# Kernel tuning notes

Measured on AMD Instinct MI355X. Metric: run time of the kernel, lower is better.

## Reference

```python
"""One layer of a conditioned hybrid decoder trunk.

Layer l (sandwich norm + adaLN modulation from per-sequence vector c):
  mod = silu(c) @ W_ada + b_ada -> (shift1, scale1, gate1, shift2, scale2, gate2)
  h   = RMSNorm_pre(x) * (1 + scale1) + shift1
  [q_lat | kv_lat | k_rope | z | xBC | dt | gate_a | gate_b] = h @ W_in   (one combined projection)
  A   = MLA(q_lat, kv_lat, k_rope) @ W_oA          (multi-head latent attention, causal)
  Bo  = Mamba2_SSD(z, xBC, dt) @ W_oB              (grouped-head SSD, causal conv, chunked scan)
  mix = (sigmoid(gate_a) * A + sigmoid(gate_b) * Bo) @ W_out
  x   = x + gate1 * RMSNorm_post(mix)
  h2  = RMSNorm_pre2(x) * (1 + scale2) + shift2
  x   = x + gate2 * RMSNorm_post2(relu(h2 @ W1)^2 @ W2)

Inputs: x (BATCH, SEQ, D_MODEL) f32, c (BATCH, D_MODEL) f32, positions (BATCH, SEQ) int32,
plus per-layer parameters stacked on a leading DEPTH axis.
Output: (BATCH, SEQ, D_MODEL).
"""
import jax, jax.numpy as jnp
from jax import lax
import numpy as np

D_MODEL = 1024
BATCH = 16
SEQ = 4096
DEPTH = 1

MLA_HEADS = 8
QK_NOPE_DIM = 128
QK_ROPE_DIM = 64
V_HEAD_DIM = 128
Q_LORA_RANK = 256
KV_LORA_RANK = 256
ROPE_THETA = 10000.0
Q_BLOCK = 128
SSM_D_INNER = 2 * D_MODEL
SSM_HEAD_DIM = 64
SSM_HEADS = SSM_D_INNER // SSM_HEAD_DIM
SSM_GROUPS = 8
SSM_HEADS_PER_GROUP = SSM_HEADS // SSM_GROUPS
SSM_STATE = 128
CONV_WIDTH = 4
SSD_CHUNK = 128
CONV_CH = SSM_D_INNER + 2 * SSM_GROUPS * SSM_STATE
D_FF = 4 * D_MODEL
EPS = 1e-6
IN_SIZES = (Q_LORA_RANK, KV_LORA_RANK, QK_ROPE_DIM, SSM_D_INNER, CONV_CH, SSM_HEADS, D_MODEL, D_MODEL)
IN_COLS = Q_LORA_RANK + KV_LORA_RANK + QK_ROPE_DIM + SSM_D_INNER + CONV_CH + SSM_HEADS + 2 * D_MODEL


def rms_norm(x, g):
    xf = x.astype(jnp.float32)
    y = xf * lax.rsqrt(jnp.mean(xf * xf, axis=-1, keepdims=True) + EPS)
    return (y * g.astype(jnp.float32)).astype(x.dtype)


def split_cols(t, sizes):
    idx = [int(v) for v in np.cumsum(sizes)[:-1]]
    return jnp.split(t, idx, axis=-1)


def rope_tables(positions):
    half = QK_ROPE_DIM // 2
    inv = ROPE_THETA ** (-jnp.arange(half, dtype=jnp.float32) / half)
    ang = positions.astype(jnp.float32)[..., None] * inv
    return jnp.cos(ang), jnp.sin(ang)


def apply_rope(t, cos, sin):
    half = QK_ROPE_DIM // 2
    t1, t2 = t[..., :half], t[..., half:]
    return jnp.concatenate([t1 * cos - t2 * sin, t1 * sin + t2 * cos], axis=-1).astype(t.dtype)


def mla_attention(q_lat, kv_lat, k_rope, positions, g_q, g_kv, w_uq, w_ukv):
    """Causal MLA: low-rank compressed q and kv, decoupled shared rotary key."""
    B, S, _ = q_lat.shape
    q = (rms_norm(q_lat, g_q) @ w_uq).reshape(B, S, MLA_HEADS, QK_NOPE_DIM + QK_ROPE_DIM)
    q_nope, q_rope = q[..., :QK_NOPE_DIM], q[..., QK_NOPE_DIM:]
    kv = (rms_norm(kv_lat, g_kv) @ w_ukv).reshape(B, S, MLA_HEADS, QK_NOPE_DIM + V_HEAD_DIM)
    k_nope, v = kv[..., :QK_NOPE_DIM], kv[..., QK_NOPE_DIM:]
    cos, sin = rope_tables(positions)
    q_rope = apply_rope(q_rope, cos[:, :, None, :], sin[:, :, None, :])
    k_rope = apply_rope(k_rope, cos, sin)
    scale = (QK_NOPE_DIM + QK_ROPE_DIM) ** -0.5
    outs = []
    for i in range(S // Q_BLOCK):
        q0, q1 = i * Q_BLOCK, (i + 1) * Q_BLOCK
        s = (jnp.einsum('bqhd,bkhd->bhqk', q_nope[:, q0:q1], k_nope[:, :q1]).astype(jnp.float32)
             + jnp.einsum('bqhr,bkr->bhqk', q_rope[:, q0:q1], k_rope[:, :q1]).astype(jnp.float32)) * scale
        causal = jnp.arange(q1)[None, :] <= jnp.arange(q0, q1)[:, None]
        p = jax.nn.softmax(jnp.where(causal, s, -jnp.inf), axis=-1).astype(v.dtype)
        outs.append(jnp.einsum('bhqk,bkhd->bqhd', p, v[:, :q1]))
    return jnp.concatenate(outs, axis=1).reshape(B, S, MLA_HEADS * V_HEAD_DIM)


def causal_depthwise_conv(u, w, b):
    S = u.shape[1]
    up = jnp.pad(u, ((0, 0), (CONV_WIDTH - 1, 0), (0, 0)))
    out = b
    for k in range(CONV_WIDTH):
        out = out + up[:, k:k + S] * w[k]
    return out


def ssd_chunked(xh, dt, A, Bm, Cm):
    """Mamba-2 SSD, chunked form, zero initial state.
    xh (B,S,G,Hg,P), dt (B,S,G,Hg) f32, A (G,Hg) f32 negative, Bm/Cm (B,S,G,N)."""
    Bsz, S, G, Hg, P = xh.shape
    N = Bm.shape[-1]
    L = SSD_CHUNK
    nc = S // L
    xdt = (xh * dt[..., None]).reshape(Bsz, nc, L, G, Hg, P)
    a_cum = jnp.cumsum((dt * A).reshape(Bsz, nc, L, G, Hg), axis=2)
    Bc = Bm.reshape(Bsz, nc, L, G, N).astype(jnp.float32)
    Cc = Cm.reshape(Bsz, nc, L, G, N).astype(jnp.float32)
    seg = a_cum[:, :, :, None] - a_cum[:, :, None, :]
    tri = jnp.tril(jnp.ones((L, L), dtype=bool))[:, :, None, None]
    decay = jnp.exp(jnp.where(tri, seg, -jnp.inf))
    cb = jnp.einsum('bclgn,bcsgn->bclsg', Cc, Bc)
    y_diag = jnp.einsum('bclsg,bclsgh,bcsghp->bclghp', cb, decay, xdt)
    decay_to_end = jnp.exp(a_cum[:, :, -1:] - a_cum)
    states = jnp.einsum('bclgn,bclgh,bclghp->bcghpn', Bc, decay_to_end, xdt)
    chunk_decay = jnp.exp(a_cum[:, :, -1])

    def step(h, inp):
        s_c, d_c = inp
        return h * d_c[..., None, None] + s_c, h

    h0 = jnp.zeros((Bsz, G, Hg, P, N), dtype=states.dtype)
    _, h_prev = lax.scan(step, h0, (jnp.moveaxis(states, 1, 0), jnp.moveaxis(chunk_decay, 1, 0)))
    h_prev = jnp.moveaxis(h_prev, 0, 1)
    y_off = jnp.einsum('bclgn,bcghpn,bclgh->bclghp', Cc, h_prev, jnp.exp(a_cum))
    return (y_diag + y_off).reshape(Bsz, S, G, Hg, P)


def mamba2_mixer(z, xbc, dt_raw, conv_w, conv_b, dt_bias, a_log, d_skip, g_ssm_out):
    B, S, _ = z.shape
    xbc = jax.nn.silu(causal_depthwise_conv(xbc, conv_w, conv_b))
    xs, Bm, Cm = split_cols(xbc, (SSM_D_INNER, SSM_GROUPS * SSM_STATE, SSM_GROUPS * SSM_STATE))
    xh = xs.reshape(B, S, SSM_GROUPS, SSM_HEADS_PER_GROUP, SSM_HEAD_DIM)
    Bm = Bm.reshape(B, S, SSM_GROUPS, SSM_STATE)
    Cm = Cm.reshape(B, S, SSM_GROUPS, SSM_STATE)
    dt = jax.nn.softplus(dt_raw.astype(jnp.float32).reshape(B, S, SSM_GROUPS, SSM_HEADS_PER_GROUP)
                         + dt_bias.astype(jnp.float32).reshape(SSM_GROUPS, SSM_HEADS_PER_GROUP))
    A = -jnp.exp(a_log.astype(jnp.float32)).reshape(SSM_GROUPS, SSM_HEADS_PER_GROUP)
    y = ssd_chunked(xh, dt, A, Bm, Cm)
    y = y + d_skip.reshape(SSM_GROUPS, SSM_HEADS_PER_GROUP)[:, :, None] * xh
    y = y.reshape(B, S, SSM_D_INNER).astype(z.dtype)
    yg = (y * jax.nn.silu(z)).reshape(B, S, SSM_GROUPS, SSM_D_INNER // SSM_GROUPS)
    yg = rms_norm(yg, g_ssm_out.reshape(SSM_GROUPS, SSM_D_INNER // SSM_GROUPS))
    return yg.reshape(B, S, SSM_D_INNER)


def setup_inputs(seed: int = 0) -> dict:
    key = jax.random.key(seed)
    ks = jax.random.split(key, 32)
    f32 = jnp.float32

    def nrm(k, shape, scale):
        return jax.random.normal(k, shape, f32) * scale

    def gain(k, shape):
        return 1.0 + 0.05 * jax.random.normal(k, shape, f32)

    Ld = DEPTH
    x = jax.random.normal(ks[0], (BATCH, SEQ, D_MODEL), f32)
    c = jax.random.normal(ks[1], (BATCH, D_MODEL), f32)
    offs = jax.random.randint(ks[2], (BATCH, 1), 0, 2048, dtype=jnp.int32)
    positions = (offs + jnp.arange(SEQ, dtype=jnp.int32)[None, :]).astype(jnp.int32)
    dt0 = jnp.exp(jax.random.uniform(ks[16], (Ld, SSM_HEADS), f32, np.log(1e-3), np.log(1e-1)))
    return {
        "x": x,
        "c": c,
        "positions": positions,
        "w_ada": nrm(ks[3], (Ld, D_MODEL, 6 * D_MODEL), 0.5 * D_MODEL ** -0.5),
        "b_ada": nrm(ks[4], (Ld, 6 * D_MODEL), 0.01),
        "g_pre_mix": gain(ks[5], (Ld, D_MODEL)),
        "g_post_mix": gain(ks[6], (Ld, D_MODEL)),
        "w_in": nrm(ks[7], (Ld, D_MODEL, IN_COLS), D_MODEL ** -0.5),
        "g_q_lat": gain(ks[8], (Ld, Q_LORA_RANK)),
        "g_kv_lat": gain(ks[9], (Ld, KV_LORA_RANK)),
        "w_uq": nrm(ks[10], (Ld, Q_LORA_RANK, MLA_HEADS * (QK_NOPE_DIM + QK_ROPE_DIM)), Q_LORA_RANK ** -0.5),
        "w_ukv": nrm(ks[11], (Ld, KV_LORA_RANK, MLA_HEADS * (QK_NOPE_DIM + V_HEAD_DIM)), KV_LORA_RANK ** -0.5),
        "w_o_attn": nrm(ks[12], (Ld, MLA_HEADS * V_HEAD_DIM, D_MODEL), (MLA_HEADS * V_HEAD_DIM) ** -0.5),
        "conv_w": nrm(ks[13], (Ld, CONV_WIDTH, CONV_CH), CONV_WIDTH ** -0.5),
        "conv_b": nrm(ks[14], (Ld, CONV_CH), 0.01),
        "dt_bias": dt0 + jnp.log(-jnp.expm1(-dt0)),
        "a_log": jnp.log(jax.random.uniform(ks[17], (Ld, SSM_HEADS), f32, 1.0, 16.0)),
        "d_skip": gain(ks[18], (Ld, SSM_HEADS)),
        "g_ssm_out": gain(ks[19], (Ld, SSM_D_INNER)),
        "w_o_ssm": nrm(ks[20], (Ld, SSM_D_INNER, D_MODEL), SSM_D_INNER ** -0.5),
        "w_out": nrm(ks[21], (Ld, D_MODEL, D_MODEL), D_MODEL ** -0.5),
        "g_pre_mlp": gain(ks[22], (Ld, D_MODEL)),
        "g_post_mlp": gain(ks[23], (Ld, D_MODEL)),
        "w_ff1": nrm(ks[24], (Ld, D_MODEL, D_FF), D_MODEL ** -0.5),
        "w_ff2": nrm(ks[25], (Ld, D_FF, D_MODEL), D_FF ** -0.5),
    }


def reference(x, c, positions, w_ada, b_ada, g_pre_mix, g_post_mix, w_in, g_q_lat, g_kv_lat,
              w_uq, w_ukv, w_o_attn, conv_w, conv_b, dt_bias, a_log, d_skip, g_ssm_out,
              w_o_ssm, w_out, g_pre_mlp, g_post_mlp, w_ff1, w_ff2):
    sc = jax.nn.silu(c)
    for l in range(DEPTH):
        mod = sc @ w_ada[l] + b_ada[l]
        shift1, scale1, gate1, shift2, scale2, gate2 = [m[:, None, :] for m in jnp.split(mod, 6, axis=-1)]
        h = rms_norm(x, g_pre_mix[l]) * (1.0 + scale1) + shift1
        q_lat, kv_lat, k_rope, z, xbc, dt_raw, gate_a, gate_b = split_cols(h @ w_in[l], IN_SIZES)
        attn = mla_attention(q_lat, kv_lat, k_rope, positions, g_q_lat[l], g_kv_lat[l], w_uq[l], w_ukv[l]) @ w_o_attn[l]
        ssm = mamba2_mixer(z, xbc, dt_raw, conv_w[l], conv_b[l], dt_bias[l], a_log[l], d_skip[l], g_ssm_out[l]) @ w_o_ssm[l]
        merged = jax.nn.sigmoid(gate_a) * attn + jax.nn.sigmoid(gate_b) * ssm
        x = x + gate1 * rms_norm(merged @ w_out[l], g_post_mix[l])
        h2 = rms_norm(x, g_pre_mlp[l]) * (1.0 + scale2) + shift2
        ff = jnp.square(jax.nn.relu(h2 @ w_ff1[l])) @ w_ff2[l]
        x = x + gate2 * rms_norm(ff, g_post_mlp[l])
    return x
```

## Files before the change

kernel.hip:

```cpp
#include <hip/hip_runtime.h>
#include <hip/hip_cooperative_groups.h>
#include <cstdio>
#include <cstdint>
namespace cg = cooperative_groups;
#ifndef DUP_ATT
#define DUP_ATT 0
#endif
#ifndef DUP_P0
#define DUP_P0 0
#endif
#ifndef DUP_SS
#define DUP_SS 0
#endif
#ifndef DUP_ROWS
#define DUP_ROWS 0
#endif
#ifndef DUP_SYNC
#define DUP_SYNC 0
#endif
#ifndef DUP_CONV
#define DUP_CONV 0
#endif
#ifndef DUP_SSDC
#define DUP_SSDC 0
// ... 150 lines not shown
#undef PG8_MMA
#undef PG8_WAIT_V
#undef PG8_WAIT_L
#undef PG8_BAR
#undef PG8_SCHED
}
}

constexpr int BATCH = 16, SEQ = 4096, DM = 1024, TT = BATCH * SEQ;
constexpr int NB = 4, TG = NB * SEQ, NROUND = BATCH / NB;
constexpr int NPROJ = 8960;
constexpr float EPS = 1e-6f;
constexpr int LDS_BYTES = 147456;
constexpr size_t MiB = 1u << 20;
constexpr size_t WS_MOD = 1 * MiB, WS_WIN = 2 * MiB, WS_WUQ = 20 * MiB, WS_WUKN = 21 * MiB, WS_WUV = 22 * MiB, WS_WOA = 23 * MiB, WS_WOB = 25 * MiB,
                 WS_WOUT = 29 * MiB, WS_WFF1 = 31 * MiB, WS_WFF2 = 39 * MiB, WS_ROPE = 48 * MiB, WS_SSQ = 64 * MiB, WS_DEC = 65 * MiB;
constexpr size_t WS_H = 66 * MiB, WS_QL = 98 * MiB, WS_KVL = 106 * MiB, WS_KR = 114 * MiB, WS_DT = 116 * MiB, WS_Z = 118 * MiB, WS_XBC = 182 * MiB,
                 WS_SGA = 310 * MiB, WS_SGB = 342 * MiB, WS_QN = 374 * MiB, WS_QR = 406 * MiB, WS_KN = 422 * MiB, WS_VT = 454 * MiB, WS_CC = 486 * MiB,
                 WS_BC = 518 * MiB, WS_BT = 550 * MiB, WS_XT = 582 * MiB, WS_ATT = 646 * MiB, WS_ST = 678 * MiB, WS_HP = 806 * MiB, WS_SSM = 870 * MiB,
                 WS_END = 934 * MiB;
constexpr size_t WS_FF1 = WS_XBC, WS_MA = WS_QN, WS_MERGED = WS_KN, WS_MIX = WS_VT, WS_FF = WS_ATT;

__device__ const double ROPE_INV[32] = {1.0, 0.7498942093324559, 0.5623413251903491, 0.4216965034285822, 0.31622776601683794, 0.23713737056616552, 0.1778279410038923, 0.1333521432163324, 0.1, 0.07498942093324558, 0.05623413251903491, 0.042169650342858224, 0.03162277660168379, 0.023713737056616554, 0.01778279410038923, 0.01333521432163324, 0.01, 0.007498942093324558, 0.005623413251903491, 0.004216965034285823, 0.0031622776601683794, 0.0023713737056616554, 0.0017782794100389228, 0.001333521432163324, 0.001, 0.0007498942093324559, 0.0005623413251903491, 0.00042169650342858224, 0.00031622776601683794, 0.00023713737056616554, 0.00017782794100389227, 0.0001333521432163324};

__device__ __forceinline__ unsigned pk2(float lo, float hi) { return pg8::cvt_pk_bf16(lo, hi); }
__device__ __forceinline__ float bflo(unsigned w) { return __builtin_bit_cast(float, w << 16); }
__device__ __forceinline__ float bfhi(unsigned w) { return __builtin_bit_cast(float, w & 0xffff0000u); }
__device__ __forceinline__ float wave_sum(float v) {
#pragma unroll
    for (int o = 1; o < 64; o <<= 1) v += __shfl_xor(v, o);
    return v;
}
__device__ __forceinline__ void st8(bf16_t* p, f32x4 a, f32x4 b) { u32x4 w; w.x = pk2(a[0], a[1]); w.y = pk2(a[2], a[3]); w.z = pk2(b[0], b[1]); w.w = pk2(b[2], b[3]); *(u32x4*)p = w; }
__device__ __forceinline__ void ld8(const bf16_t* p, f32x4& a, f32x4& b) { const u32x4 w = *(const u32x4*)p; a[0] = bflo(w.x); a[1] = bfhi(w.x); a[2] = bflo(w.y); a[3] = bfhi(w.y); b[0] = bflo(w.z); b[1] = bfhi(w.z); b[2] = bflo(w.w); b[3] = bfhi(w.w); }
__device__ __forceinline__ float sigm(float x) { return 1.f / (1.f + __expf(-x)); }
__device__ __forceinline__ float silu(float x) { return x / (1.f + __expf(-x)); }
__device__ __forceinline__ float softplus(float x) {
    const float e = __expf(-fabsf(x));
    const float l = e < 0.03125f ? e * (1.f - e * (0.5f - e * (0.33333334f - 0.25f * e))) : __logf(1.f + e);
    return fmaxf(x, 0.f) + l;
}
__device__ __forceinline__ float bf2f_lds(const LAS unsigned char* p) { return __builtin_bit_cast(float, (unsigned)(*(const LAS unsigned short*)p) << 16); }
__device__ __forceinline__ float dot4(f32x4 a) { return (a[0] * a[0] + a[1] * a[1]) + (a[2] * a[2] + a[3] * a[3]); }
#define LDS_WAIT() asm volatile("s_waitcnt lgkmcnt(0)" ::: "memory")

__device__ __forceinline__ int srcmap(int map, int r) {
    if (map == 0) return r;
    if (map == 1) {
        if (r < 512) return r;
        if (r < 6656) return r + 64;
        if (r < 8704) return r + 96;
// ... 18 lines not shown
    const int c = lane & 7;
#pragma unroll
    for (int j = 0; j < 4; ++j) { const int n = (lane >> 3) + 8 * j; const LAS float* s = scr + (8 * c) * 33 + n;
        u32x4 o; o.x = pk2(s[0 * 33], s[1 * 33]); o.y = pk2(s[2 * 33], s[3 * 33]); o.z = pk2(s[4 * 33], s[5 * 33]); o.w = pk2(s[6 * 33], s[7 * 33]);
        *(u32x4*)(WT + (size_t)(n0 + n) * K + k0 + 8 * c) = o; }
    LDS_WAIT(); asm volatile("" ::: "memory");
}

#define ACC_T const f32x4 (&acc)[2][2][4][2]
struct EpiProj {
    static constexpr bool PERM = true, AFTER_DRAIN = false;
    bf16_t *QL, *KVL, *KR, *Z, *XBC, *SGA, *SGB; float* DT; float *ssq_q, *ssq_kv; const float* rope; const float* dt_bias; int tbase;
    __device__ __forceinline__ void operator()(ACC_T, const pg8::Unit& u, int wr, int wc, int fr, int fq) const {
        const int pn = u.pn, row0 = u.pm * 256 + wr * 64 + fr, cw = wc * 32 + 8 * fq;
        if (pn < 2) {
            bf16_t* O = pn == 0 ? QL : KVL; float* sq = (pn == 0 ? ssq_q : ssq_kv) + tbase;
#pragma unroll
            for (int ai = 0; ai < 2; ++ai)
#pragma unroll
                for (int m = 0; m < 4; ++m) { const int row = row0 + ai * 128 + m * 16; float s = 0.f;
#pragma unroll
                    for (int bj = 0; bj < 2; ++bj) { const f32x4 v0 = acc[ai][bj][m][0], v1 = acc[ai][bj][m][1]; st8(O + (unsigned)row * 256u + cw + bj * 128, v0, v1); s += dot4(v0) + dot4(v1); }
                    s += __shfl_xor(s, 16); s += __shfl_xor(s, 32);
                    if (fq == 0) unsafeAtomicAdd(sq + row, s); }
        } else if (pn < 26) {
            bf16_t* O; int ld, c0; if (pn < 10) { O = Z; ld = 2048; c0 = (pn - 2) * 256; } else { O = XBC; ld = 4096; c0 = (pn - 10) * 256; }
#pragma unroll
            for (int ai = 0; ai < 2; ++ai)
#pragma unroll
                for (int m = 0; m < 4; ++m) { const int row = row0 + ai * 128 + m * 16;
#pragma unroll
                    for (int bj = 0; bj < 2; ++bj) st8(O + (unsigned)row * (unsigned)ld + c0 + cw + bj * 128, acc[ai][bj][m][0], acc[ai][bj][m][1]); }
        } else if (pn < 34) {
            bf16_t* O = pn < 30 ? SGA : SGB; const int c0 = ((pn - 26) & 3) * 256;
#pragma unroll
            for (int ai = 0; ai < 2; ++ai)
#pragma unroll
                for (int m = 0; m < 4; ++m) { const int row = row0 + ai * 128 + m * 16;
#pragma unroll
// ... 25 lines not shown
#pragma unroll
                        for (int e = 0; e < 4; ++e) { v0[e] = softplus(v0[e]); v1[e] = softplus(v1[e]); }
                        *(f32x4*)(DT + (unsigned)row * 32u + i0) = v0; *(f32x4*)(DT + (unsigned)row * 32u + i0 + 4) = v1; asm volatile("" ::: "memory"); }
            }
        }
    }
};
struct EpiQ {
    static constexpr bool PERM = true, AFTER_DRAIN = false;
    bf16_t *QN, *QR; const float* ssq; const float* rope; int tbase; float c2;
    __device__ __forceinline__ void operator()(ACC_T, const pg8::Unit& u, int wr, int wc, int fr, int fq) const {
        const int pn = u.pn, row0 = u.pm * 256 + wr * 64 + fr, cw = wc * 32 + 8 * fq;
#pragma unroll
        for (int ai = 0; ai < 2; ++ai)
#pragma unroll
            for (int m = 0; m < 4; ++m) { const int row = row0 + ai * 128 + m * 16; const float rs = rsqrtf(ssq[tbase + row] * (1.f / 256.f) + EPS) * c2;
#pragma unroll
                for (int bj = 0; bj < 2; ++bj) { const f32x4 v0 = acc[ai][bj][m][0] * rs, v1 = acc[ai][bj][m][1] * rs;
                    if (pn < 4) st8(QN + (unsigned)row * 1024u + pn * 256 + cw + bj * 128, v0, v1);
                    else { const int colr = (pn - 4) * 256 + cw + bj * 128, g8 = (colr & 63) >> 3;
                        const f32x4* rp = (const f32x4*)(rope + (unsigned)((tbase + row) * 64 + 8 * g8)); const f32x4 c01 = rp[0], c23 = rp[1];
                        f32x4 o1, o2;
                        o1[0] = v0[0] * c01[0] - v1[0] * c01[1]; o2[0] = v0[0] * c01[1] + v1[0] * c01[0];
                        o1[1] = v0[1] * c01[2] - v1[1] * c01[3]; o2[1] = v0[1] * c01[3] + v1[1] * c01[2];
                        o1[2] = v0[2] * c23[0] - v1[2] * c23[1]; o2[2] = v0[2] * c23[1] + v1[2] * c23[0];
                        o1[3] = v0[3] * c23[2] - v1[3] * c23[3]; o2[3] = v0[3] * c23[3] + v1[3] * c23[2];
                        st8(QR + (unsigned)row * 512u + colr, o1, o2); } }
                asm volatile("" ::: "memory"); }
    }
};
struct EpiRowScale {
    static constexpr bool PERM = true, AFTER_DRAIN = false;
    bf16_t* O; int ldc; const float* ssq; int tbase;
    __device__ __forceinline__ void operator()(ACC_T, const pg8::Unit& u, int wr, int wc, int fr, int fq) const {
        const int row0 = u.pm * 256 + wr * 64 + fr, col0 = u.pn * 256 + wc * 32 + 8 * fq;
#pragma unroll
        for (int ai = 0; ai < 2; ++ai)
#pragma unroll
            for (int m = 0; m < 4; ++m) { const int row = row0 + ai * 128 + m * 16; const float rs = rsqrtf(ssq[tbase + row] * (1.f / 256.f) + EPS);
#pragma unroll
                for (int bj = 0; bj < 2; ++bj) st8(O + (unsigned)row * (unsigned)ldc + col0 + bj * 128, acc[ai][bj][m][0] * rs, acc[ai][bj][m][1] * rs);
                asm volatile("" ::: "memory"); }
    }
};
struct EpiColScale {
    static constexpr bool PERM = true, AFTER_DRAIN = false;
    bf16_t* O; int ldc; const float* ssq; int tbase;
    __device__ __forceinline__ void operator()(ACC_T, const pg8::Unit& u, int wr, int wc, int fr, int fq) const {
        const int row0 = u.pm * 256 + wr * 64 + fr, col0 = u.pn * 256 + wc * 32 + 8 * fq;
#pragma unroll
        for (int bj = 0; bj < 2; ++bj) {
            f32x4 r0 = *(const f32x4*)(ssq + tbase + col0 + bj * 128), r1 = *(const f32x4*)(ssq + tbase + col0 + bj * 128 + 4);
#pragma unroll
            for (int e = 0; e < 4; ++e) { r0[e] = rsqrtf(r0[e] * (1.f / 256.f) + EPS); r1[e] = rsqrtf(r1[e] * (1.f / 256.f) + EPS); }
#pragma unroll
            for (int ai = 0; ai < 2; ++ai)
#pragma unroll
                for (int m = 0; m < 4; ++m) { const int row = row0 + ai * 128 + m * 16; st8(O + (unsigned)row * (unsigned)ldc + col0 + bj * 128, acc[ai][bj][m][0] * r0, acc[ai][bj][m][1] * r1); }
            asm volatile("" ::: "memory");
        }
    }
};
template <int MODE> struct EpiGate {
    static constexpr bool PERM = true, AFTER_DRAIN = false;
    bf16_t* O; const bf16_t* G; const bf16_t* P;
    __device__ __forceinline__ void operator()(ACC_T, const pg8::Unit& u, int wr, int wc, int fr, int fq) const {
        const int row0 = u.pm * 256 + wr * 64 + fr, col0 = u.pn * 256 + wc * 32 + 8 * fq;
// ... 9 lines not shown
                asm volatile("" ::: "memory"); }
    }
};
struct EpiSsq {
    static constexpr bool PERM = true, AFTER_DRAIN = false;
    bf16_t* O; int ldc; float* ssq; int tbase;
    __device__ __forceinline__ void operator()(ACC_T, const pg8::Unit& u, int wr, int wc, int fr, int fq) const {
        const int row0 = u.pm * 256 + wr * 64 + fr, col0 = u.pn * 256 + wc * 32 + 8 * fq;
#pragma unroll
        for (int ai = 0; ai < 2; ++ai)
#pragma unroll
            for (int m = 0; m < 4; ++m) { const int row = row0 + ai * 128 + m * 16; float s = 0.f;
#pragma unroll
                for (int bj = 0; bj < 2; ++bj) { const f32x4 v0 = acc[ai][bj][m][0], v1 = acc[ai][bj][m][1]; st8(O + (unsigned)row * (unsigned)ldc + col0 + bj * 128, v0, v1); s += dot4(v0) + dot4(v1); }
                s += __shfl_xor(s, 16); s += __shfl_xor(s, 32);
                if (fq == 0) unsafeAtomicAdd(ssq + tbase + row, s); }
    }
};
struct EpiRelu2 {
    static constexpr bool PERM = true, AFTER_DRAIN = false;
    bf16_t* O; int ldc;
    __device__ __forceinline__ void operator()(ACC_T, const pg8::Unit& u, int wr, int wc, int fr, int fq) const {
        const int row0 = u.pm * 256 + wr * 64 + fr, col0 = u.pn * 256 + wc * 32 + 8 * fq;
#pragma unroll
        for (int ai = 0; ai < 2; ++ai)
#pragma unroll
            for (int m = 0; m < 4; ++m) { const int row = row0 + ai * 128 + m * 16;
#pragma unroll
                for (int bj = 0; bj < 2; ++bj) { f32x4 v0 = acc[ai][bj][m][0], v1 = acc[ai][bj][m][1];
#pragma unroll
                    for (int e = 0; e < 4; ++e) { const float a = fmaxf(v0[e], 0.f), b = fmaxf(v1[e], 0.f); v0[e] = a * a; v1[e] = b * b; }
// ... 251 lines not shown
    for (int it = gw; it < NIT; it += NGW) {
        int r = it;
        if (r < I0) { transpose_item(INF(7), 1024, 8800, (bf16_t*)(ws + WS_WIN), 1, nullptr, 280, scr, r, lane); continue; } r -= I0;
        if (r < I1) { transpose_item(INF(10), 256, 1536, (bf16_t*)(ws + WS_WUQ), 2, INF(8), 48, scr, r, lane); continue; } r -= I1;
        if (r < I2) { transpose_item(INF(11), 256, 2048, (bf16_t*)(ws + WS_WUKN), 3, INF(9), 32, scr, r, lane); continue; } r -= I2;
        if (r < I3) { transpose_item(INF(11), 256, 2048, (bf16_t*)(ws + WS_WUV), 4, INF(9), 32, scr, r, lane); continue; } r -= I3;
        if (r < I4) { transpose_item(INF(12), 1024, 1024, (bf16_t*)(ws + WS_WOA), 0, nullptr, 32, scr, r, lane); continue; } r -= I4;
        if (r < I5) { transpose_item(INF(19), 2048, 1024, (bf16_t*)(ws + WS_WOB), 0, nullptr, 32, scr, r, lane); continue; } r -= I5;
        if (r < I6) { transpose_item(INF(20), 1024, 1024, (bf16_t*)(ws + WS_WOUT), 0, nullptr, 32, scr, r, lane); continue; } r -= I6;
        if (r < I7) { transpose_item(INF(23), 1024, 4096, (bf16_t*)(ws + WS_WFF1), 0, nullptr, 128, scr, r, lane); continue; } r -= I7;
        transpose_item(INF(24), 4096, 1024, (bf16_t*)(ws + WS_WFF2), 0, nullptr, 32, scr, r, lane);
    }
}
__device__ __forceinline__ void ph_rope_zero() {
    const int tid = ltid(), G = lgrid(), bx = lbid();
    unsigned char* ws = WSB(); float* ROPE = (float*)(ws + WS_ROPE); float* SSQ = (float*)(ws + WS_SSQ); const int* positions = (const int*)in_ptr(2);
    for (int idx = bx * 512 + tid; idx < TT * 32; idx += G * 512) {
        const int t = idx >> 5, i = idx & 31;
        const double ang = (double)positions[t] * ROPE_INV[i];
        const double n = __builtin_rint(ang * 0.15915494309189535);
        const double r = ang - n * 6.283185307179586476925, x2 = r * r;
        double ts = r, s = r, tc = 1.0, c = 1.0;
#pragma unroll
        for (int k = 1; k <= 13; ++k) { ts *= -x2 * (1.0 / (double)((2 * k) * (2 * k + 1))); s += ts; tc *= -x2 * (1.0 / (double)((2 * k - 1) * (2 * k))); c += tc; }
        *(f32x2*)(ROPE + (size_t)idx * 2) = (f32x2){(float)c, (float)s};
    }
    for (int idx = bx * 512 + tid; idx < 4 * TT; idx += G * 512) SSQ[idx] = 0.f;
}
__device__ __forceinline__ void ph_final_rows(int pb) {
    const int tid = ltid(), lane = tid & 63, wid = __builtin_amdgcn_readfirstlane(tid >> 6), G = lgrid(), bx = lbid();
    const int gw = bx * 8 + wid, NGW = G * 8;
    unsigned char* ws = WSB(); const float* SSQ_FF = (const float*)(ws + WS_SSQ) + 3 * TT; const float* MOD = (const float*)(ws + WS_MOD); const bf16_t* FF = (const bf16_t*)(ws + WS_FF);
    const float* g_post_mlp = INF(22); float* out = OUTP();
    for (int m = gw; m < TG; m += NGW) { const int t = pb + m, b = t >> 12;
        const float rs = rsqrtf(SSQ_FF[t] * (1.f / 1024.f) + EPS); const float* gate2 = MOD + b * 6144 + 5120;
#pragma unroll
        for (int j = 0; j < 4; ++j) { const int c0 = 4 * lane + 256 * j; const u32x2 w = *(const u32x2*)(FF + (size_t)m * 1024 + c0);
            f32x4 f = {bflo(w.x), bfhi(w.x), bflo(w.y), bfhi(w.y)}; const f32x4 g = *(const f32x4*)(g_post_mlp + c0), ga = *(const f32x4*)(gate2 + c0);
            f32x4* op = (f32x4*)(out + (size_t)t * 1024 + c0); *op = *op + ga * (f * rs * g); } }
}
__device__ __forceinline__ void ph_hrows(int tbase) {
    const int tid = ltid(), lane = tid & 63, wid = __builtin_amdgcn_readfirstlane(tid >> 6), G = lgrid(), bx = lbid();
    const int gw = bx * 8 + wid, NGW = G * 8;
    unsigned char* ws = WSB(); const float* MOD = (const float*)(ws + WS_MOD); bf16_t* H = (bf16_t*)(ws + WS_H);
    const float* x = INF(0); const float* g_pre_mix = INF(5);
    for (int m = gw; m < TG; m += NGW) { const int t = tbase + m, b = t >> 12;
        const f32x4* xr = (const f32x4*)(x + (size_t)t * 1024) + lane; f32x4 v[4]; float s = 0.f;
#pragma unroll
        for (int j = 0; j < 4; ++j) { v[j] = xr[64 * j]; s += dot4(v[j]); }
        const float rs = rsqrtf(wave_sum(s) * (1.f / 1024.f) + EPS); const float* shift = MOD + b * 6144; const float* scale = shift + 1024;
#pragma unroll
        for (int j = 0; j < 4; ++j) { const int c0 = 4 * lane + 256 * j; const f32x4 g = *(const f32x4*)(g_pre_mix + c0), sc = *(const f32x4*)(scale + c0), sh = *(const f32x4*)(shift + c0);
            const f32x4 hv = v[j] * rs * g * (sc + 1.f) + sh; u32x2 w; w.x = pk2(hv[0], hv[1]); w.y = pk2(hv[2], hv[3]); *(u32x2*)(H + (size_t)m * 1024 + c0) = w; } }
}
__device__ __forceinline__ void ph_proj(LAS unsigned char* lds, int tbase) {
    unsigned char* ws = WSB(); const int G = lgrid(), bx = lbid();
    pg8::Gemm g{(const bf16_t*)(ws + WS_H), (const bf16_t*)(ws + WS_WIN), TG, NPROJ, 1024}; pg8::StaticOrder S; S.init(TG, NPROJ, G, bx);
    float* SSQ = (float*)(ws + WS_SSQ);
    EpiProj E{(bf16_t*)(ws + WS_QL), (bf16_t*)(ws + WS_KVL), (bf16_t*)(ws + WS_KR), (bf16_t*)(ws + WS_Z), (bf16_t*)(ws + WS_XBC), (bf16_t*)(ws + WS_SGA), (bf16_t*)(ws + WS_SGB),
              (float*)(ws + WS_DT), SSQ, SSQ + TT, (const float*)(ws + WS_ROPE), INF(15), tbase};
    pg8::gemm_phase<EpiProj, pg8::StaticOrder, true, true>(lds, g, S, E);
}
__device__ __forceinline__ void ph_upq(LAS unsigned char* lds, int tbase) {
    unsigned char* ws = WSB(); const int G = lgrid(), bx = lbid();
    pg8::Gemm g{(const bf16_t*)(ws + WS_QL), (const bf16_t*)(ws + WS_WUQ), TG, 1536, 256}; pg8::StaticOrder S; S.init(TG, 1536, G, bx);
    EpiQ E{(bf16_t*)(ws + WS_QN), (bf16_t*)(ws + WS_QR), (const float*)(ws + WS_SSQ), (const float*)(ws + WS_ROPE), tbase, 0.07216878364870322f * 1.4426950408889634f};
    pg8::gemm_phase<EpiQ, pg8::StaticOrder, true, true>(lds, g, S, E);
}
__device__ __forceinline__ void ph_upk(LAS unsigned char* lds, int tbase) {
    unsigned char* ws = WSB(); const int G = lgrid(), bx = lbid();
    pg8::Gemm g{(const bf16_t*)(ws + WS_KVL), (const bf16_t*)(ws + WS_WUKN), TG, 1024, 256}; pg8::StaticOrder S; S.init(TG, 1024, G, bx);
    EpiRowScale E{(bf16_t*)(ws + WS_KN), 1024, (const float*)(ws + WS_SSQ) + TT, tbase};
    pg8::gemm_phase<EpiRowScale, pg8::StaticOrder, true, true>(lds, g, S, E);
}
__device__ __forceinline__ void ph_upv(LAS unsigned char* lds, int tbase) {
    unsigned char* ws = WSB(); const int G = lgrid(), bx = lbid();
    pg8::Gemm g{(const bf16_t*)(ws + WS_WUV), (const bf16_t*)(ws + WS_KVL), 1024, TG, 256}; pg8::StaticOrder S; S.init(1024, TG, G, bx);
    EpiColScale E{(bf16_t*)(ws + WS_VT), TG, (const float*)(ws + WS_SSQ) + TT, tbase};
    pg8::gemm_phase<EpiColScale, pg8::StaticOrder, true, true>(lds, g, S, E);
}
__device__ __forceinline__ void ph_conv(LAS unsigned char* lds) {
    const int tid = ltid(), lane = tid & 63, wid = __builtin_amdgcn_readfirstlane(tid >> 6), G = lgrid(), bx = lbid();
    const int gw = bx * 8 + wid, NGW = G * 8;
    unsigned char* ws = WSB(); const bf16_t* XBC = (const bf16_t*)(ws + WS_XBC);
    const float* conv_w = INF(13); const float* conv_b = INF(14);
    LAS unsigned char* tile = lds + wid * 16768;
    for (int item = gw; item < NB * 32 * 64; item += NGW) {
        const int slab = item & 63, c = (item >> 6) & 31, b = item >> 11;
        const int ch0 = slab * 64;
        {
            u32x4 v[16];
            const bf16_t* src = XBC + (unsigned)((b * SEQ + c * 128) * 4096 + ch0);
#pragma unroll
// ... 102 lines not shown
    const bf16_t* KR = (const bf16_t*)(ws + WS_KR); const bf16_t* VT = (const bf16_t*)(ws + WS_VT); bf16_t* ATT = (bf16_t*)(ws + WS_ATT);
    for (int pi = bx; pi < NB * 64; pi += G) { const int b = pi >> 6, h = (pi >> 3) & 7, j = pi & 7;
#pragma unroll 1
        for (int k = 0; k < 2; ++k) attn_unit(lds, QN, QR, KN, KR, VT, ATT, b, h, k ? j : 15 - j); }
    __syncthreads();
}
__device__ __forceinline__ void ph_ssdc(LAS unsigned char* lds) {
    const int tid = ltid(), lane = tid & 63, wid = __builtin_amdgcn_readfirstlane(tid >> 6), G = lgrid(), bx = lbid();
    unsigned char* ws = WSB(); const float* DT = (const float*)(ws + WS_DT); const float* a_log = INF(16);
    LAS unsigned char* Cs = lds; LAS unsigned char* Bs = lds + 32768; LAS unsigned char* XTs = lds + 65536;
    LAS float* dts = (LAS float*)(lds + 131072); LAS float* acs = dts + 512; LAS float* rowp = acs + 512;
    const int r32 = lane & 31, hf = lane >> 5, h = wid >> 1, wl = wid & 1;
    for (int item = bx; item < NB * 32 * 8; item += G) {
        const int bl = item, g = item & 7, c = (item >> 3) & 31, b = item >> 8;
        const int trow0 = b * SEQ + c * 128;
        {
            int tid = ltid(); const int lane = tid & 63;
            const bf16_t* cc = (const bf16_t*)(ws + WS_CC) + (size_t)bl * 16384; const bf16_t* bc = (const bf16_t*)(ws + WS_BC) + (size_t)bl * 16384; const bf16_t* xt = (const bf16_t*)(ws + WS_XT) + (size_t)bl * 32768;
            {
                u32x4 v[8];
#pragma unroll
                for (int i = 0; i < 4; ++i) { v[i] = *(const u32x4*)(cc + (unsigned)((tid + 512 * i) * 8)); v[4 + i] = *(const u32x4*)(bc + (unsigned)((tid + 512 * i) * 8)); }
#pragma unroll
                for (int i = 0; i < 4; ++i) { const int p = tid + 512 * i, r = p >> 4, cp = (p & 15) ^ (r & 15);
                    *(LAS u32x4*)(Cs + r * 256 + cp * 16) = v[i]; *(LAS u32x4*)(Bs + r * 256 + cp * 16) = v[4 + i]; }
            }
            asm volatile("" ::: "memory");
            {
                u32x4 v[8];
#pragma unroll
// ... 12 lines not shown
                acs[wid * 128 + 2 * lane] = excl + x0; acs[wid * 128 + 2 * lane + 1] = excl + x1;
                dts[wid * 128 + 2 * lane] = d0; dts[wid * 128 + 2 * lane + 1] = d1;
            }
        }
        __syncthreads();
        f32x16 yacc[2][2];
#pragma unroll
        for (int li = 0; li < 2; ++li)
#pragma unroll
            for (int pb = 0; pb < 2; ++pb)
#pragma unroll
                for (int r = 0; r < 16; ++r) yacc[li][pb][r] = 0.f;
        const int sw = r32 & 15;
#pragma unroll
        for (int pb = 0; pb < 2; ++pb) {
            const bf16_t* hp = (const bf16_t*)(ws + WS_HP) + ((size_t)bl * 4 + h) * 8192 + (unsigned)((pb * 32 + r32) * 128 + hf * 8);
            bf16x8 hpf[8];
#pragma unroll
            for (int ks = 0; ks < 8; ++ks) hpf[ks] = *(const bf16x8*)(hp + ks * 16);
#pragma unroll
            for (int li = 0; li < 2; ++li) { const int lb = li == 0 ? (wl ? 1 : 0) : (wl ? 2 : 3);
                const LAS unsigned char* crow = Cs + (lb * 32 + r32) * 256;
#pragma unroll
                for (int ks = 0; ks < 8; ++ks) yacc[li][pb] = __builtin_amdgcn_mfma_f32_32x32x16_bf16(hpf[ks], *(const LAS bf16x8*)(crow + (((2 * ks + hf) ^ sw) * 16)), yacc[li][pb], 0, 0, 0);
            }
        }
        const float dsk = INF(17)[g * 4 + h];
#pragma unroll
        for (int li = 0; li < 2; ++li) {
            const int lb = li == 0 ? (wl ? 1 : 0) : (wl ? 2 : 3);
            const int l = lb * 32 + r32;
            const float al = acs[h * 128 + l];
            { const float ea = __expf(al);
#pragma unroll
              for (int pb = 0; pb < 2; ++pb)
#pragma unroll
                  for (int r = 0; r < 16; ++r) yacc[li][pb][r] *= ea; }
            const LAS unsigned char* crow = Cs + (lb * 32 + r32) * 256;
#pragma unroll 1
// ... 57 lines not shown
    unsigned char* ws = WSB(); const int G = lgrid(), bx = lbid();
    pg8::Gemm g{(const bf16_t*)(ws + WS_ATT), (const bf16_t*)(ws + WS_WOA), TG, 1024, 1024}; pg8::StaticOrder S; S.init(TG, 1024, G, bx);
    EpiGate<0> E{(bf16_t*)(ws + WS_MA), (const bf16_t*)(ws + WS_SGA), nullptr};
    pg8::gemm_phase<EpiGate<0>, pg8::StaticOrder, true, true>(lds, g, S, E);
    asm volatile("s_waitcnt vmcnt(0)" ::: "memory");
}
__device__ __forceinline__ void ph_merge_b(LAS unsigned char* lds) {
    unsigned char* ws = WSB(); const int G = lgrid(), bx = lbid();
    pg8::Gemm g{(const bf16_t*)(ws + WS_SSM), (const bf16_t*)(ws + WS_WOB), TG, 1024, 2048}; pg8::StaticOrder S; S.init(TG, 1024, G, bx);
    EpiGate<1> E{(bf16_t*)(ws + WS_MERGED), (const bf16_t*)(ws + WS_SGB), (const bf16_t*)(ws + WS_MA)};
    pg8::gemm_phase<EpiGate<1>, pg8::StaticOrder, true, true>(lds, g, S, E);
}
__device__ __forceinline__ void ph_mix(LAS unsigned char* lds, int tbase) {
    unsigned char* ws = WSB(); const int G = lgrid(), bx = lbid();
    pg8::Gemm g{(const bf16_t*)(ws + WS_MERGED), (const bf16_t*)(ws + WS_WOUT), TG, 1024, 1024}; pg8::StaticOrder S; S.init(TG, 1024, G, bx);
    EpiSsq E{(bf16_t*)(ws + WS_MIX), 1024, (float*)(ws + WS_SSQ) + 2 * TT, tbase};
    pg8::gemm_phase<EpiSsq, pg8::StaticOrder, true, true>(lds, g, S, E);
}
__device__ __forceinline__ void ph_x1rows(int tbase) {
    const int tid = ltid(), lane = tid & 63, wid = __builtin_amdgcn_readfirstlane(tid >> 6), G = lgrid(), bx = lbid();
    const int gw = bx * 8 + wid, NGW = G * 8;
    unsigned char* ws = WSB(); const float* SSQ_MIX = (const float*)(ws + WS_SSQ) + 2 * TT; const float* MOD = (const float*)(ws + WS_MOD);
    const bf16_t* MIX = (const bf16_t*)(ws + WS_MIX); bf16_t* H = (bf16_t*)(ws + WS_H);
    const float* x = INF(0); const float* g_post_mix = INF(6); const float* g_pre_mlp = INF(21); float* out = OUTP();
    for (int m = gw; m < TG; m += NGW) { const int t = tbase + m, b = t >> 12;
        const float rs1 = rsqrtf(SSQ_MIX[t] * (1.f / 1024.f) + EPS); const float* mod = MOD + b * 6144;
        f32x4 v[4]; float s = 0.f;
#pragma unroll
        for (int j = 0; j < 4; ++j) { const int c0 = 4 * lane + 256 * j; const u32x2 w = *(const u32x2*)(MIX + (size_t)m * 1024 + c0);
            const f32x4 f = {bflo(w.x), bfhi(w.x), bflo(w.y), bfhi(w.y)}; const f32x4 g = *(const f32x4*)(g_post_mix + c0), ga = *(const f32x4*)(mod + 2048 + c0);
            v[j] = *(const f32x4*)(x + (size_t)t * 1024 + c0) + ga * (f * rs1 * g); *(f32x4*)(out + (size_t)t * 1024 + c0) = v[j]; s += dot4(v[j]); }
        const float rs2 = rsqrtf(wave_sum(s) * (1.f / 1024.f) + EPS);
#pragma unroll
        for (int j = 0; j < 4; ++j) { const int c0 = 4 * lane + 256 * j; const f32x4 g = *(const f32x4*)(g_pre_mlp + c0), sc = *(const f32x4*)(mod + 4096 + c0), sh = *(const f32x4*)(mod + 3072 + c0);
            const f32x4 hv = v[j] * rs2 * g * (sc + 1.f) + sh; u32x2 w; w.x = pk2(hv[0], hv[1]); w.y = pk2(hv[2], hv[3]); *(u32x2*)(H + (size_t)m * 1024 + c0) = w; } }
}
__device__ __forceinline__ void ph_ff1(LAS unsigned char* lds) {
    unsigned char* ws = WSB(); const int G = lgrid(), bx = lbid();
    pg8::Gemm g{(const bf16_t*)(ws + WS_H), (const bf16_t*)(ws + WS_WFF1), TG, 4096, 1024}; pg8::StaticOrder S; S.init(TG, 4096, G, bx);
    EpiRelu2 E{(bf16_t*)(ws + WS_FF1), 4096};
    pg8::gemm_phase<EpiRelu2, pg8::StaticOrder, true, true>(lds, g, S, E);
}
__device__ __forceinline__ void ph_ff2(LAS unsigned char* lds, int tbase) {
    unsigned char* ws = WSB(); const int G = lgrid(), bx = lbid();
    pg8::Gemm g{(const bf16_t*)(ws + WS_FF1), (const bf16_t*)(ws + WS_WFF2), TG, 1024, 4096}; pg8::StaticOrder S; S.init(TG, 1024, G, bx);
    EpiSsq E{(bf16_t*)(ws + WS_FF), 1024, (float*)(ws + WS_SSQ) + 3 * TT, tbase};
    pg8::gemm_phase<EpiSsq, pg8::StaticOrder, true, true>(lds, g, S, E);
}

__global__ void __launch_bounds__(512, 2) mega(Args a) {
    extern __shared__ __attribute__((aligned(16))) unsigned char lds_raw[];
    LAS unsigned char* lds = (LAS unsigned char*)lds_raw;
    cg::grid_group grid = cg::this_grid();
    volatile LAS unsigned* bst = (volatile LAS unsigned*)(lds + LDS_BYTES - 64);
    if (threadIdx.x < 2) bst[threadIdx.x] = 0u;
    __syncthreads();
    XcdBarrier xbar = xcd_barrier_post((unsigned*)a.ws, bst);
#ifndef NO_MOD
    ph_mod(lds);
#endif
#ifndef NO_WCP
// ... 87 lines not shown
```

Baseline: 6.271 ms.

## Replace RMS sum-of-squares atomics with per-slice partial buffers and faster math helpers

Each GEMM epilogue now writes its row sum-of-squares into a separate slice (one per column wave or tile) instead of doing atomic adds, and consumers sum the slices. This removes the global float atomics and the zeroing pass in the rope phase, at the cost of extra partial-sum reads and a larger workspace. The change also switches bf16 packing to a compiler vector convert, rewrites sigmoid/silu with native exp2 and rcp intrinsics, and hoists the HP fragment loads in the SSD chunk phase ahead of the other loads.

New measurement: 6.064 ms. -3.3%, faster.

```diff
diff --git a/kernel.hip b/kernel.hip
--- a/kernel.hip
+++ b/kernel.hip
@@ -188,16 +188,18 @@
 constexpr int LDS_BYTES = 147456;
 constexpr size_t MiB = 1u << 20;
 constexpr size_t WS_MOD = 1 * MiB, WS_WIN = 2 * MiB, WS_WUQ = 20 * MiB, WS_WUKN = 21 * MiB, WS_WUV = 22 * MiB, WS_WOA = 23 * MiB, WS_WOB = 25 * MiB,
-                 WS_WOUT = 29 * MiB, WS_WFF1 = 31 * MiB, WS_WFF2 = 39 * MiB, WS_ROPE = 48 * MiB, WS_SSQ = 64 * MiB, WS_DEC = 65 * MiB;
+                 WS_WOUT = 29 * MiB, WS_WFF1 = 31 * MiB, WS_WFF2 = 39 * MiB, WS_ROPE = 48 * MiB, WS_DEC = 65 * MiB;
 constexpr size_t WS_H = 66 * MiB, WS_QL = 98 * MiB, WS_KVL = 106 * MiB, WS_KR = 114 * MiB, WS_DT = 116 * MiB, WS_Z = 118 * MiB, WS_XBC = 182 * MiB,
                  WS_SGA = 310 * MiB, WS_SGB = 342 * MiB, WS_QN = 374 * MiB, WS_QR = 406 * MiB, WS_KN = 422 * MiB, WS_VT = 454 * MiB, WS_CC = 486 * MiB,
                  WS_BC = 518 * MiB, WS_BT = 550 * MiB, WS_XT = 582 * MiB, WS_ATT = 646 * MiB, WS_ST = 678 * MiB, WS_HP = 806 * MiB, WS_SSM = 870 * MiB,
-                 WS_END = 934 * MiB;
+                 WS_SSQ = 934 * MiB, WS_END = 944 * MiB;
+constexpr int SQ_Q = 0, SQ_KV = 4 * TT, SQ_MIX = 8 * TT, SQ_FF = 24 * TT;
 constexpr size_t WS_FF1 = WS_XBC, WS_MA = WS_QN, WS_MERGED = WS_KN, WS_MIX = WS_VT, WS_FF = WS_ATT;
 
 __device__ const double ROPE_INV[32] = {1.0, 0.7498942093324559, 0.5623413251903491, 0.4216965034285822, 0.31622776601683794, 0.23713737056616552, 0.1778279410038923, 0.1333521432163324, 0.1, 0.07498942093324558, 0.05623413251903491, 0.042169650342858224, 0.03162277660168379, 0.023713737056616554, 0.01778279410038923, 0.01333521432163324, 0.01, 0.007498942093324558, 0.005623413251903491, 0.004216965034285823, 0.0031622776601683794, 0.0023713737056616554, 0.0017782794100389228, 0.001333521432163324, 0.001, 0.0007498942093324559, 0.0005623413251903491, 0.00042169650342858224, 0.00031622776601683794, 0.00023713737056616554, 0.00017782794100389227, 0.0001333521432163324};
 
-__device__ __forceinline__ unsigned pk2(float lo, float hi) { return pg8::cvt_pk_bf16(lo, hi); }
+typedef __bf16 bf16x2_t __attribute__((ext_vector_type(2)));
+__device__ __forceinline__ unsigned pk2(float lo, float hi) { const f32x2 v = {lo, hi}; const bf16x2_t b = __builtin_convertvector(v, bf16x2_t); return __builtin_bit_cast(unsigned, b); }
 __device__ __forceinline__ float bflo(unsigned w) { return __builtin_bit_cast(float, w << 16); }
 __device__ __forceinline__ float bfhi(unsigned w) { return __builtin_bit_cast(float, w & 0xffff0000u); }
 __device__ __forceinline__ float wave_sum(float v) {
@@ -207,8 +209,8 @@
 }
 __device__ __forceinline__ void st8(bf16_t* p, f32x4 a, f32x4 b) { u32x4 w; w.x = pk2(a[0], a[1]); w.y = pk2(a[2], a[3]); w.z = pk2(b[0], b[1]); w.w = pk2(b[2], b[3]); *(u32x4*)p = w; }
 __device__ __forceinline__ void ld8(const bf16_t* p, f32x4& a, f32x4& b) { const u32x4 w = *(const u32x4*)p; a[0] = bflo(w.x); a[1] = bfhi(w.x); a[2] = bflo(w.y); a[3] = bfhi(w.y); b[0] = bflo(w.z); b[1] = bfhi(w.z); b[2] = bflo(w.w); b[3] = bfhi(w.w); }
-__device__ __forceinline__ float sigm(float x) { return 1.f / (1.f + __expf(-x)); }
-__device__ __forceinline__ float silu(float x) { return x / (1.f + __expf(-x)); }
+__device__ __forceinline__ float sigm(float x) { return __builtin_amdgcn_rcpf(1.f + __builtin_amdgcn_exp2f(-1.4426950408889634f * x)); }
+__device__ __forceinline__ float silu(float x) { return x * __builtin_amdgcn_rcpf(1.f + __builtin_amdgcn_exp2f(-1.4426950408889634f * x)); }
 __device__ __forceinline__ float softplus(float x) {
     const float e = __expf(-fabsf(x));
     const float l = e < 0.03125f ? e * (1.f - e * (0.5f - e * (0.33333334f - 0.25f * e))) : __logf(1.f + e);
@@ -257,7 +259,7 @@
     __device__ __forceinline__ void operator()(ACC_T, const pg8::Unit& u, int wr, int wc, int fr, int fq) const {
         const int pn = u.pn, row0 = u.pm * 256 + wr * 64 + fr, cw = wc * 32 + 8 * fq;
         if (pn < 2) {
-            bf16_t* O = pn == 0 ? QL : KVL; float* sq = (pn == 0 ? ssq_q : ssq_kv) + tbase;
+            bf16_t* O = pn == 0 ? QL : KVL; float* sq = (pn == 0 ? ssq_q : ssq_kv) + wc * TT + tbase;
 #pragma unroll
             for (int ai = 0; ai < 2; ++ai)
 #pragma unroll
@@ -265,7 +267,7 @@
 #pragma unroll
                     for (int bj = 0; bj < 2; ++bj) { const f32x4 v0 = acc[ai][bj][m][0], v1 = acc[ai][bj][m][1]; st8(O + (unsigned)row * 256u + cw + bj * 128, v0, v1); s += dot4(v0) + dot4(v1); }
                     s += __shfl_xor(s, 16); s += __shfl_xor(s, 32);
-                    if (fq == 0) unsafeAtomicAdd(sq + row, s); }
+                    if (fq == 0) sq[row] = s; }
         } else if (pn < 26) {
             bf16_t* O; int ld, c0; if (pn < 10) { O = Z; ld = 2048; c0 = (pn - 2) * 256; } else { O = XBC; ld = 4096; c0 = (pn - 10) * 256; }
 #pragma unroll
@@ -321,7 +323,7 @@
 #pragma unroll
         for (int ai = 0; ai < 2; ++ai)
 #pragma unroll
-            for (int m = 0; m < 4; ++m) { const int row = row0 + ai * 128 + m * 16; const float rs = rsqrtf(ssq[tbase + row] * (1.f / 256.f) + EPS) * c2;
+            for (int m = 0; m < 4; ++m) { const int row = row0 + ai * 128 + m * 16; const float* sp = ssq + tbase + row; const float rs = rsqrtf(((sp[0] + sp[TT]) + (sp[2 * TT] + sp[3 * TT])) * (1.f / 256.f) + EPS) * c2;
 #pragma unroll
                 for (int bj = 0; bj < 2; ++bj) { const f32x4 v0 = acc[ai][bj][m][0] * rs, v1 = acc[ai][bj][m][1] * rs;
                     if (pn < 4) st8(QN + (unsigned)row * 1024u + pn * 256 + cw + bj * 128, v0, v1);
@@ -344,7 +346,7 @@
 #pragma unroll
         for (int ai = 0; ai < 2; ++ai)
 #pragma unroll
-            for (int m = 0; m < 4; ++m) { const int row = row0 + ai * 128 + m * 16; const float rs = rsqrtf(ssq[tbase + row] * (1.f / 256.f) + EPS);
+            for (int m = 0; m < 4; ++m) { const int row = row0 + ai * 128 + m * 16; const float* sp = ssq + tbase + row; const float rs = rsqrtf(((sp[0] + sp[TT]) + (sp[2 * TT] + sp[3 * TT])) * (1.f / 256.f) + EPS);
 #pragma unroll
                 for (int bj = 0; bj < 2; ++bj) st8(O + (unsigned)row * (unsigned)ldc + col0 + bj * 128, acc[ai][bj][m][0] * rs, acc[ai][bj][m][1] * rs);
                 asm volatile("" ::: "memory"); }
@@ -357,7 +359,9 @@
         const int row0 = u.pm * 256 + wr * 64 + fr, col0 = u.pn * 256 + wc * 32 + 8 * fq;
 #pragma unroll
         for (int bj = 0; bj < 2; ++bj) {
-            f32x4 r0 = *(const f32x4*)(ssq + tbase + col0 + bj * 128), r1 = *(const f32x4*)(ssq + tbase + col0 + bj * 128 + 4);
+            const float* sp = ssq + tbase + col0 + bj * 128;
+            f32x4 r0 = (*(const f32x4*)sp + *(const f32x4*)(sp + TT)) + (*(const f32x4*)(sp + 2 * TT) + *(const f32x4*)(sp + 3 * TT));
+            f32x4 r1 = (*(const f32x4*)(sp + 4) + *(const f32x4*)(sp + TT + 4)) + (*(const f32x4*)(sp + 2 * TT + 4) + *(const f32x4*)(sp + 3 * TT + 4));
 #pragma unroll
             for (int e = 0; e < 4; ++e) { r0[e] = rsqrtf(r0[e] * (1.f / 256.f) + EPS); r1[e] = rsqrtf(r1[e] * (1.f / 256.f) + EPS); }
 #pragma unroll
@@ -397,7 +401,7 @@
 #pragma unroll
                 for (int bj = 0; bj < 2; ++bj) { const f32x4 v0 = acc[ai][bj][m][0], v1 = acc[ai][bj][m][1]; st8(O + (unsigned)row * (unsigned)ldc + col0 + bj * 128, v0, v1); s += dot4(v0) + dot4(v1); }
                 s += __shfl_xor(s, 16); s += __shfl_xor(s, 32);
-                if (fq == 0) unsafeAtomicAdd(ssq + tbase + row, s); }
+                if (fq == 0) ssq[(u.pn * 4 + wc) * TT + tbase + row] = s; }
     }
 };
 struct EpiRelu2 {
@@ -679,7 +683,7 @@
 }
 __device__ __forceinline__ void ph_rope_zero() {
     const int tid = ltid(), G = lgrid(), bx = lbid();
-    unsigned char* ws = WSB(); float* ROPE = (float*)(ws + WS_ROPE); float* SSQ = (float*)(ws + WS_SSQ); const int* positions = (const int*)in_ptr(2);
+    unsigned char* ws = WSB(); float* ROPE = (float*)(ws + WS_ROPE); const int* positions = (const int*)in_ptr(2);
     for (int idx = bx * 512 + tid; idx < TT * 32; idx += G * 512) {
         const int t = idx >> 5, i = idx & 31;
         const double ang = (double)positions[t] * ROPE_INV[i];
@@ -690,15 +694,15 @@
         for (int k = 1; k <= 13; ++k) { ts *= -x2 * (1.0 / (double)((2 * k) * (2 * k + 1))); s += ts; tc *= -x2 * (1.0 / (double)((2 * k - 1) * (2 * k))); c += tc; }
         *(f32x2*)(ROPE + (size_t)idx * 2) = (f32x2){(float)c, (float)s};
     }
-    for (int idx = bx * 512 + tid; idx < 4 * TT; idx += G * 512) SSQ[idx] = 0.f;
 }
 __device__ __forceinline__ void ph_final_rows(int pb) {
     const int tid = ltid(), lane = tid & 63, wid = __builtin_amdgcn_readfirstlane(tid >> 6), G = lgrid(), bx = lbid();
     const int gw = bx * 8 + wid, NGW = G * 8;
-    unsigned char* ws = WSB(); const float* SSQ_FF = (const float*)(ws + WS_SSQ) + 3 * TT; const float* MOD = (const float*)(ws + WS_MOD); const bf16_t* FF = (const bf16_t*)(ws + WS_FF);
+    unsigned char* ws = WSB(); const float* SSQ_FF = (const float*)(ws + WS_SSQ) + SQ_FF; const float* MOD = (const float*)(ws + WS_MOD); const bf16_t* FF = (const bf16_t*)(ws + WS_FF);
     const float* g_post_mlp = INF(22); float* out = OUTP();
     for (int m = gw; m < TG; m += NGW) { const int t = pb + m, b = t >> 12;
-        const float rs = rsqrtf(SSQ_FF[t] * (1.f / 1024.f) + EPS); const float* gate2 = MOD + b * 6144 + 5120;
+        float sv = lane < 16 ? SSQ_FF[lane * TT + t] : 0.f; sv += __shfl_xor(sv, 1); sv += __shfl_xor(sv, 2); sv += __shfl_xor(sv, 4); sv += __shfl_xor(sv, 8); sv = __shfl(sv, 0);
+        const float rs = rsqrtf(sv * (1.f / 1024.f) + EPS); const float* gate2 = MOD + b * 6144 + 5120;
 #pragma unroll
         for (int j = 0; j < 4; ++j) { const int c0 = 4 * lane + 256 * j; const u32x2 w = *(const u32x2*)(FF + (size_t)m * 1024 + c0);
             f32x4 f = {bflo(w.x), bfhi(w.x), bflo(w.y), bfhi(w.y)}; const f32x4 g = *(const f32x4*)(g_post_mlp + c0), ga = *(const f32x4*)(gate2 + c0);
@@ -723,25 +727,25 @@
     pg8::Gemm g{(const bf16_t*)(ws + WS_H), (const bf16_t*)(ws + WS_WIN), TG, NPROJ, 1024}; pg8::StaticOrder S; S.init(TG, NPROJ, G, bx);
     float* SSQ = (float*)(ws + WS_SSQ);
     EpiProj E{(bf16_t*)(ws + WS_QL), (bf16_t*)(ws + WS_KVL), (bf16_t*)(ws + WS_KR), (bf16_t*)(ws + WS_Z), (bf16_t*)(ws + WS_XBC), (bf16_t*)(ws + WS_SGA), (bf16_t*)(ws + WS_SGB),
-              (float*)(ws + WS_DT), SSQ, SSQ + TT, (const float*)(ws + WS_ROPE), INF(15), tbase};
+              (float*)(ws + WS_DT), SSQ + SQ_Q, SSQ + SQ_KV, (const float*)(ws + WS_ROPE), INF(15), tbase};
     pg8::gemm_phase<EpiProj, pg8::StaticOrder, true, true>(lds, g, S, E);
 }
 __device__ __forceinline__ void ph_upq(LAS unsigned char* lds, int tbase) {
     unsigned char* ws = WSB(); const int G = lgrid(), bx = lbid();
     pg8::Gemm g{(const bf16_t*)(ws + WS_QL), (const bf16_t*)(ws + WS_WUQ), TG, 1536, 256}; pg8::StaticOrder S; S.init(TG, 1536, G, bx);
-    EpiQ E{(bf16_t*)(ws + WS_QN), (bf16_t*)(ws + WS_QR), (const float*)(ws + WS_SSQ), (const float*)(ws + WS_ROPE), tbase, 0.07216878364870322f * 1.4426950408889634f};
+    EpiQ E{(bf16_t*)(ws + WS_QN), (bf16_t*)(ws + WS_QR), (const float*)(ws + WS_SSQ) + SQ_Q, (const float*)(ws + WS_ROPE), tbase, 0.07216878364870322f * 1.4426950408889634f};
     pg8::gemm_phase<EpiQ, pg8::StaticOrder, true, true>(lds, g, S, E);
 }
 __device__ __forceinline__ void ph_upk(LAS unsigned char* lds, int tbase) {
     unsigned char* ws = WSB(); const int G = lgrid(), bx = lbid();
     pg8::Gemm g{(const bf16_t*)(ws + WS_KVL), (const bf16_t*)(ws + WS_WUKN), TG, 1024, 256}; pg8::StaticOrder S; S.init(TG, 1024, G, bx);
-    EpiRowScale E{(bf16_t*)(ws + WS_KN), 1024, (const float*)(ws + WS_SSQ) + TT, tbase};
+    EpiRowScale E{(bf16_t*)(ws + WS_KN), 1024, (const float*)(ws + WS_SSQ) + SQ_KV, tbase};
     pg8::gemm_phase<EpiRowScale, pg8::StaticOrder, true, true>(lds, g, S, E);
 }
 __device__ __forceinline__ void ph_upv(LAS unsigned char* lds, int tbase) {
     unsigned char* ws = WSB(); const int G = lgrid(), bx = lbid();
     pg8::Gemm g{(const bf16_t*)(ws + WS_WUV), (const bf16_t*)(ws + WS_KVL), 1024, TG, 256}; pg8::StaticOrder S; S.init(1024, TG, G, bx);
-    EpiColScale E{(bf16_t*)(ws + WS_VT), TG, (const float*)(ws + WS_SSQ) + TT, tbase};
+    EpiColScale E{(bf16_t*)(ws + WS_VT), TG, (const float*)(ws + WS_SSQ) + SQ_KV, tbase};
     pg8::gemm_phase<EpiColScale, pg8::StaticOrder, true, true>(lds, g, S, E);
 }
 __device__ __forceinline__ void ph_conv(LAS unsigned char* lds) {
@@ -874,6 +878,11 @@
     for (int item = bx; item < NB * 32 * 8; item += G) {
         const int bl = item, g = item & 7, c = (item >> 3) & 31, b = item >> 8;
         const int trow0 = b * SEQ + c * 128;
+        bf16x8 hpf[2][8];
+#pragma unroll
+        for (int pb = 0; pb < 2; ++pb) { const bf16_t* hp = (const bf16_t*)(ws + WS_HP) + ((size_t)bl * 4 + h) * 8192 + (unsigned)((pb * 32 + r32) * 128 + hf * 8);
+#pragma unroll
+            for (int ks = 0; ks < 8; ++ks) hpf[pb][ks] = *(const bf16x8*)(hp + ks * 16); }
         {
             int tid = ltid(); const int lane = tid & 63;
             const bf16_t* cc = (const bf16_t*)(ws + WS_CC) + (size_t)bl * 16384; const bf16_t* bc = (const bf16_t*)(ws + WS_BC) + (size_t)bl * 16384; const bf16_t* xt = (const bf16_t*)(ws + WS_XT) + (size_t)bl * 32768;
@@ -916,15 +925,11 @@
         const int sw = r32 & 15;
 #pragma unroll
         for (int pb = 0; pb < 2; ++pb) {
-            const bf16_t* hp = (const bf16_t*)(ws + WS_HP) + ((size_t)bl * 4 + h) * 8192 + (unsigned)((pb * 32 + r32) * 128 + hf * 8);
-            bf16x8 hpf[8];
-#pragma unroll
-            for (int ks = 0; ks < 8; ++ks) hpf[ks] = *(const bf16x8*)(hp + ks * 16);
 #pragma unroll
             for (int li = 0; li < 2; ++li) { const int lb = li == 0 ? (wl ? 1 : 0) : (wl ? 2 : 3);
                 const LAS unsigned char* crow = Cs + (lb * 32 + r32) * 256;
 #pragma unroll
-                for (int ks = 0; ks < 8; ++ks) yacc[li][pb] = __builtin_amdgcn_mfma_f32_32x32x16_bf16(hpf[ks], *(const LAS bf16x8*)(crow + (((2 * ks + hf) ^ sw) * 16)), yacc[li][pb], 0, 0, 0);
+                for (int ks = 0; ks < 8; ++ks) yacc[li][pb] = __builtin_amdgcn_mfma_f32_32x32x16_bf16(hpf[pb][ks], *(const LAS bf16x8*)(crow + (((2 * ks + hf) ^ sw) * 16)), yacc[li][pb], 0, 0, 0);
             }
         }
         const float dsk = INF(17)[g * 4 + h];
@@ -1012,17 +1017,18 @@
 __device__ __forceinline__ void ph_mix(LAS unsigned char* lds, int tbase) {
     unsigned char* ws = WSB(); const int G = lgrid(), bx = lbid();
     pg8::Gemm g{(const bf16_t*)(ws + WS_MERGED), (const bf16_t*)(ws + WS_WOUT), TG, 1024, 1024}; pg8::StaticOrder S; S.init(TG, 1024, G, bx);
-    EpiSsq E{(bf16_t*)(ws + WS_MIX), 1024, (float*)(ws + WS_SSQ) + 2 * TT, tbase};
+    EpiSsq E{(bf16_t*)(ws + WS_MIX), 1024, (float*)(ws + WS_SSQ) + SQ_MIX, tbase};
     pg8::gemm_phase<EpiSsq, pg8::StaticOrder, true, true>(lds, g, S, E);
 }
 __device__ __forceinline__ void ph_x1rows(int tbase) {
     const int tid = ltid(), lane = tid & 63, wid = __builtin_amdgcn_readfirstlane(tid >> 6), G = lgrid(), bx = lbid();
     const int gw = bx * 8 + wid, NGW = G * 8;
-    unsigned char* ws = WSB(); const float* SSQ_MIX = (const float*)(ws + WS_SSQ) + 2 * TT; const float* MOD = (const float*)(ws + WS_MOD);
+    unsigned char* ws = WSB(); const float* SSQ_MIX = (const float*)(ws + WS_SSQ) + SQ_MIX; const float* MOD = (const float*)(ws + WS_MOD);
     const bf16_t* MIX = (const bf16_t*)(ws + WS_MIX); bf16_t* H = (bf16_t*)(ws + WS_H);
     const float* x = INF(0); const float* g_post_mix = INF(6); const float* g_pre_mlp = INF(21); float* out = OUTP();
     for (int m = gw; m < TG; m += NGW) { const int t = tbase + m, b = t >> 12;
-        const float rs1 = rsqrtf(SSQ_MIX[t] * (1.f / 1024.f) + EPS); const float* mod = MOD + b * 6144;
+        float sv = lane < 16 ? SSQ_MIX[lane * TT + t] : 0.f; sv += __shfl_xor(sv, 1); sv += __shfl_xor(sv, 2); sv += __shfl_xor(sv, 4); sv += __shfl_xor(sv, 8); sv = __shfl(sv, 0);
+        const float rs1 = rsqrtf(sv * (1.f / 1024.f) + EPS); const float* mod = MOD + b * 6144;
         f32x4 v[4]; float s = 0.f;
 #pragma unroll
         for (int j = 0; j < 4; ++j) { const int c0 = 4 * lane + 256 * j; const u32x2 w = *(const u32x2*)(MIX + (size_t)m * 1024 + c0);
@@ -1042,7 +1048,7 @@
 __device__ __forceinline__ void ph_ff2(LAS unsigned char* lds, int tbase) {
     unsigned char* ws = WSB(); const int G = lgrid(), bx = lbid();
     pg8::Gemm g{(const bf16_t*)(ws + WS_FF1), (const bf16_t*)(ws + WS_WFF2), TG, 1024, 4096}; pg8::StaticOrder S; S.init(TG, 1024, G, bx);
-    EpiSsq E{(bf16_t*)(ws + WS_FF), 1024, (float*)(ws + WS_SSQ) + 3 * TT, tbase};
+    EpiSsq E{(bf16_t*)(ws + WS_FF), 1024, (float*)(ws + WS_SSQ) + SQ_FF, tbase};
     pg8::gemm_phase<EpiSsq, pg8::StaticOrder, true, true>(lds, g, S, E);
 }
 
```
